# Kernel optimization log

Hardware: AMD Instinct MI355X
Metric: run time of the kernel (lower is better)

Reference implementation:

```python
"""Hybrid decoder trunk: 4 post-norm (DeepNorm) layers with macaron SwiGLU channel mixing.

Even layers: RG-LRU (Griffin) and sliding-window GQA with attention sinks run as parallel
head groups behind one combined input projection and one output projection.
Odd layers: gated linear attention (GLA, chunked) with a low-rank forget gate.
Input  x: (BATCH, SEQ, D_MODEL) float32.  Output: (BATCH, SEQ, D_MODEL).
"""
import math
import jax, jax.numpy as jnp
from jax import lax

D_MODEL = 2048
BATCH = 2
SEQ = 4096
DEPTH = 4

LRU_WIDTH = D_MODEL // 2
LRU_HEADS = 16
LRU_BLOCK = LRU_WIDTH // LRU_HEADS
CONV_WIDTH = 4
LRU_C = 8.0
SWA_HEAD_DIM = 64
SWA_Q_HEADS = (D_MODEL // 2) // SWA_HEAD_DIM
SWA_KV_HEADS = 2
SWA_GROUP = SWA_Q_HEADS // SWA_KV_HEADS
WINDOW = 128
QBLOCK = 128
REL_BUCKETS = 32
REL_MAX_DIST = 128
GLA_HEADS = 4
GLA_DK = D_MODEL // 2
GLA_DV = D_MODEL
GLA_HK = GLA_DK // GLA_HEADS
GLA_HV = GLA_DV // GLA_HEADS
GLA_RANK = 16
GLA_TAU = 16.0
GLA_CHUNK = 64
D_FF = 5632
DN_ALPHA = (2.0 * DEPTH) ** 0.25
DN_BETA = (8.0 * DEPTH) ** -0.25
LN_EPS = 1e-5
RMS_EPS = 1e-6

N_EVEN = (DEPTH + 1) // 2
N_ODD = DEPTH // 2
SWA_Q_W = SWA_Q_HEADS * SWA_HEAD_DIM
SWA_KV_W = SWA_KV_HEADS * SWA_HEAD_DIM
EVEN_IN = 2 * LRU_WIDTH + SWA_Q_W + 2 * SWA_KV_W
EVEN_MIX = LRU_WIDTH + SWA_Q_W
ODD_IN = 2 * GLA_DK + 2 * GLA_DV + GLA_RANK


def layer_norm(x, g, b):
    xf = x.astype(jnp.float32)
    mu = jnp.mean(xf, -1, keepdims=True)
    var = jnp.mean(jnp.square(xf - mu), -1, keepdims=True)
    y = (xf - mu) * lax.rsqrt(var + LN_EPS) * g.astype(jnp.float32) + b.astype(jnp.float32)
    return y.astype(x.dtype)


def swiglu(x, w_gate, w_up, w_down):
    return (jax.nn.silu(x @ w_gate) * (x @ w_up)) @ w_down


def causal_conv(x, w, b):
    y = lax.conv_general_dilated(x, w[:, None, :], window_strides=(1,),
                                 padding=[(CONV_WIDTH - 1, 0)],
                                 dimension_numbers=('NWC', 'WIO', 'NWC'),
                                 feature_group_count=x.shape[-1])
    return y + b


def _lin_combine(c1, c2):
    a1, b1 = c1
    a2, b2 = c2
    return a1 * a2, a2 * b1 + b2


def rg_lru(xc, wa, ba, wx, bx, lam):
    B, T, W = xc.shape
    f32 = jnp.float32
    xf = xc.astype(f32)
    xb = xf.reshape(B, T, LRU_HEADS, LRU_BLOCK)
    r = jax.nn.sigmoid(jnp.einsum('bthi,hij->bthj', xb, wa.astype(f32)).reshape(B, T, W) + ba.astype(f32))
    i = jax.nn.sigmoid(jnp.einsum('bthi,hij->bthj', xb, wx.astype(f32)).reshape(B, T, W) + bx.astype(f32))
    log_a = -LRU_C * r * jax.nn.softplus(-lam.astype(f32))
    a = jnp.exp(log_a)
    u = jnp.sqrt(-jnp.expm1(2.0 * log_a)) * (i * xf)
    _, h = lax.associative_scan(_lin_combine, (a, u), axis=1)
    return h.astype(xc.dtype)


def t5_bucket(dist):
    max_exact = REL_BUCKETS // 2
    d = jnp.maximum(dist, 0)
    large = max_exact + (jnp.log(jnp.maximum(d, 1).astype(jnp.float32) / max_exact)
                         / math.log(REL_MAX_DIST / max_exact) * (REL_BUCKETS - max_exact)).astype(jnp.int32)
    large = jnp.minimum(large, REL_BUCKETS - 1)
    return jnp.where(d < max_exact, d, large)


def swa_attention(q, k, v, sinks, rel_bias):
    B, T, _ = q.shape
    nb = T // QBLOCK
    f32 = jnp.float32
    qb = q.astype(f32).reshape(B, nb, QBLOCK, SWA_KV_HEADS, SWA_GROUP, SWA_HEAD_DIM)
    def band(t):
        tp = jnp.pad(t.astype(f32), ((0, 0), (QBLOCK, 0), (0, 0)))
        tp = tp.reshape(B, nb + 1, QBLOCK, SWA_KV_HEADS, SWA_HEAD_DIM)
        return jnp.concatenate([tp[:, :-1], tp[:, 1:]], axis=2)
    kb, vb = band(k), band(v)
    s = jnp.einsum('bnqhgd,bnkhd->bnhgqk', qb, kb) * (SWA_HEAD_DIM ** -0.5)
    qi = jnp.arange(QBLOCK)[:, None]
    kj = jnp.arange(2 * QBLOCK)[None, :]
    dist = qi + QBLOCK - kj
    bias = rel_bias.astype(f32)[t5_bucket(dist)]
    bias = jnp.transpose(bias, (2, 0, 1)).reshape(SWA_KV_HEADS, SWA_GROUP, QBLOCK, 2 * QBLOCK)
    key_abs = jnp.arange(nb)[:, None, None] * QBLOCK + kj[None] - QBLOCK
    mask = (dist >= 0)[None] & (dist < WINDOW)[None] & (key_abs >= 0)
    s = jnp.where(mask[None, :, None, None], s + bias, -jnp.inf)
    sink = sinks.astype(f32).reshape(SWA_KV_HEADS, SWA_GROUP)[:, :, None, None]
    m = jnp.maximum(jnp.max(s, -1, keepdims=True), sink)
    p = jnp.exp(s - m)
    p = p / (jnp.sum(p, -1, keepdims=True) + jnp.exp(sink - m))
    o = jnp.einsum('bnhgqk,bnkhd->bnqhgd', p, vb)
    return o.reshape(B, T, SWA_Q_W).astype(q.dtype)


def even_mixer(h, w_in, conv_w, conv_b, wa, ba, wx, bx, lam, sinks, w_out, rel_bias):
    proj = h @ w_in
    cuts = [LRU_WIDTH, 2 * LRU_WIDTH, 2 * LRU_WIDTH + SWA_Q_W, 2 * LRU_WIDTH + SWA_Q_W + SWA_KV_W]
    xa, ga, q, k, v = jnp.split(proj, cuts, axis=-1)
    ya = jax.nn.gelu(ga) * rg_lru(causal_conv(xa, conv_w, conv_b), wa, ba, wx, bx, lam)
    yb = swa_attention(q, k, v, sinks, rel_bias)
    return jnp.concatenate([ya, yb], axis=-1) @ w_out


def gla_chunked(q, k, v, log_g):
    B, T, H, dk = q.shape
    dv = v.shape[-1]
    nc = T // GLA_CHUNK
    f32 = jnp.float32
    def to_chunks(t):
        t = t.astype(f32).reshape(B, nc, GLA_CHUNK, H, t.shape[-1])
        return jnp.transpose(t, (1, 0, 3, 2, 4))
    causal = jnp.tril(jnp.ones((GLA_CHUNK, GLA_CHUNK), bool))
    def step(S, inp):
        qc, kc, vc, gc = inp
        b = jnp.cumsum(gc, axis=2)
        o_inter = jnp.einsum('bhcd,bhde->bhce', qc * jnp.exp(b), S)
        diff = b[:, :, :, None, :] - b[:, :, None, :, :]
        decay = jnp.exp(jnp.where(causal[:, :, None], diff, -jnp.inf))
        A = jnp.einsum('bhtd,bhsd,bhtsd->bhts', qc, kc, decay)
        o_intra = jnp.einsum('bhts,bhse->bhte', A, vc)
        b_last = b[:, :, -1:, :]
        S = jnp.exp(b_last[:, :, 0, :])[..., None] * S + \
            jnp.einsum('bhcd,bhce->bhde', kc * jnp.exp(b_last - b), vc)
        return S, o_inter + o_intra
    S0 = jnp.zeros((B, H, dk, dv), f32)
    _, o = lax.scan(step, S0, (to_chunks(q) * (dk ** -0.5), to_chunks(k), to_chunks(v), to_chunks(log_g)))
    return jnp.transpose(o, (1, 0, 3, 2, 4)).reshape(B, T, H, dv)


def odd_mixer(h, w_in, w_alpha2, b_alpha, norm_g, w_out):
    B, T, _ = h.shape
    proj = h @ w_in
    cuts = [GLA_DK, 2 * GLA_DK, 2 * GLA_DK + GLA_DV, 2 * GLA_DK + 2 * GLA_DV]
    q, k, v, r, a_lr = jnp.split(proj, cuts, axis=-1)
    alpha_logit = (a_lr @ w_alpha2 + b_alpha).astype(jnp.float32)
    log_g = jax.nn.log_sigmoid(alpha_logit) / GLA_TAU
    o = gla_chunked(q.reshape(B, T, GLA_HEADS, GLA_HK), k.reshape(B, T, GLA_HEADS, GLA_HK),
                    v.reshape(B, T, GLA_HEADS, GLA_HV), log_g.reshape(B, T, GLA_HEADS, GLA_HK))
    o = o * lax.rsqrt(jnp.mean(jnp.square(o), -1, keepdims=True) + RMS_EPS) * norm_g.astype(jnp.float32)
    o = o.reshape(B, T, GLA_DV).astype(h.dtype) * jax.nn.silu(r)
    return o @ w_out


def setup_inputs(seed: int = 0) -> dict:
    key = jax.random.key(seed)
    ks = jax.random.split(key, 24)
    f32 = jnp.float32
    def nrm(k, shape, scale):
        return jax.random.normal(k, shape, f32) * scale
    u = jax.random.uniform(ks[10], (N_EVEN, LRU_WIDTH), f32, 0.9, 0.999)
    s = u ** (1.0 / LRU_C)
    lru_lambda = jnp.log(s / (1.0 - s))
    return {
        "x": nrm(ks[0], (BATCH, SEQ, D_MODEL), 1.0),
        "ffn_w_gate": nrm(ks[1], (DEPTH, 2, D_MODEL, D_FF), D_MODEL ** -0.5),
        "ffn_w_up": nrm(ks[2], (DEPTH, 2, D_MODEL, D_FF), D_MODEL ** -0.5),
        "ffn_w_down": nrm(ks[3], (DEPTH, 2, D_FF, D_MODEL), DN_BETA * D_FF ** -0.5),
        "ln_g": 1.0 + nrm(ks[4], (DEPTH, 3, D_MODEL), 0.02),
        "ln_b": nrm(ks[5], (DEPTH, 3, D_MODEL), 0.02),
        "even_w_in": nrm(ks[6], (N_EVEN, D_MODEL, EVEN_IN), D_MODEL ** -0.5),
        "conv_w": nrm(ks[7], (N_EVEN, CONV_WIDTH, LRU_WIDTH), CONV_WIDTH ** -0.5),
        "conv_b": nrm(ks[8], (N_EVEN, LRU_WIDTH), 0.02),
        "lru_wa": nrm(ks[9], (N_EVEN, LRU_HEADS, LRU_BLOCK, LRU_BLOCK), LRU_BLOCK ** -0.5),
        "lru_ba": nrm(ks[11], (N_EVEN, LRU_WIDTH), 0.02),
        "lru_wx": nrm(ks[12], (N_EVEN, LRU_HEADS, LRU_BLOCK, LRU_BLOCK), LRU_BLOCK ** -0.5),
        "lru_bx": nrm(ks[13], (N_EVEN, LRU_WIDTH), 0.02),
        "lru_lambda": lru_lambda,
        "swa_sinks": nrm(ks[14], (N_EVEN, SWA_Q_HEADS), 1.0),
        "even_w_out": nrm(ks[15], (N_EVEN, EVEN_MIX, D_MODEL), DN_BETA * EVEN_MIX ** -0.5),
        "rel_bias": nrm(ks[16], (REL_BUCKETS, SWA_Q_HEADS), 0.5),
        "odd_w_in": nrm(ks[17], (N_ODD, D_MODEL, ODD_IN), D_MODEL ** -0.5),
        "gla_w_alpha2": nrm(ks[18], (N_ODD, GLA_RANK, GLA_DK), GLA_RANK ** -0.5),
        "gla_b_alpha": nrm(ks[19], (N_ODD, GLA_DK), 0.02),
        "gla_norm_g": 1.0 + nrm(ks[20], (N_ODD, GLA_HV), 0.02),
        "odd_w_out": nrm(ks[21], (N_ODD, GLA_DV, D_MODEL), DN_BETA * GLA_DV ** -0.5),
    }


def reference(x, ffn_w_gate, ffn_w_up, ffn_w_down, ln_g, ln_b, even_w_in, conv_w, conv_b,
              lru_wa, lru_ba, lru_wx, lru_bx, lru_lambda, swa_sinks, even_w_out, rel_bias,
              odd_w_in, gla_w_alpha2, gla_b_alpha, gla_norm_g, odd_w_out):
    for l in range(DEPTH):
        ff = swiglu(x, ffn_w_gate[l, 0], ffn_w_up[l, 0], ffn_w_down[l, 0])
        x = layer_norm(DN_ALPHA * x + 0.5 * ff, ln_g[l, 0], ln_b[l, 0])
        j = l // 2
        if l % 2 == 0:
            mix = even_mixer(x, even_w_in[j], conv_w[j], conv_b[j], lru_wa[j], lru_ba[j],
                             lru_wx[j], lru_bx[j], lru_lambda[j], swa_sinks[j], even_w_out[j], rel_bias)
        else:
            mix = odd_mixer(x, odd_w_in[j], gla_w_alpha2[j], gla_b_alpha[j], gla_norm_g[j], odd_w_out[j])
        x = layer_norm(DN_ALPHA * x + mix, ln_g[l, 1], ln_b[l, 1])
        ff = swiglu(x, ffn_w_gate[l, 1], ffn_w_up[l, 1], ffn_w_down[l, 1])
        x = layer_norm(DN_ALPHA * x + 0.5 * ff, ln_g[l, 2], ln_b[l, 2])
    return x
```

## Files before the change

### kernel.hip

```cpp
#include <hip/hip_runtime.h>
#include <cstdio>
#include <cstdint>
namespace pg8 {
#define PG8_LAS __attribute__((address_space(3)))
typedef unsigned short bf16_t;
typedef short bf16x8 __attribute__((ext_vector_type(8)));
typedef float f32x4 __attribute__((ext_vector_type(4)));
typedef unsigned u32x4 __attribute__((ext_vector_type(4)));
constexpr int BM = 256, BK = 64, HALF = 128, HTB = HALF * BK * 2  , STAGE_BYTES = 8 * HTB, NXCD = 8, WGM = 8;

__host__ __device__ __forceinline__ int lds_byte(int r, int c) { const int st = (r >> 4) * 2 + (c >> 5), rr = r & 15, cc = c & 31, ob = rr * 64 + cc * 2; return st * 1024 + (ob ^ (((ob >> 9) & 1) << 5)); }
__host__ __device__ __forceinline__ void stage_rc(int b, int& R, int& C) { const int st = b / 1024, sb = b % 1024, swz = sb ^ (((sb >> 9) & 1) << 5); R = (st >> 1) * 16 + swz / 64; C = (st & 1) * 32 + (swz % 64) / 2; }
__host__ __device__ __forceinline__ int perm32(int rho) { const int n = rho >> 4, i = rho & 15; return 8 * (i >> 2) + 4 * n + (i & 3); }

struct Unit { int pm, pn; };
struct Gemm { const bf16_t* A; const bf16_t* Bt; int M, N, K; };

struct StaticOrder {
    int nM, nN, nwg, G, c;
    __host__ __device__ void init(int M, int N, int G_, int c_) { nM = M / BM; nN = N / BM; nwg = nM * nN; G = G_; c = c_; }
    __host__ __device__ bool next(int i, Unit& u) const {
        const long L = (long)i * G + c; if (L >= nwg) return false;
        int wgid = (int)L; { const int q = nwg / NXCD, r = nwg % NXCD, xcd = wgid % NXCD, off = wgid / NXCD; wgid = (xcd < r ? xcd * (q + 1) : r * (q + 1) + (xcd - r) * q) + off; }
        const int nig = WGM * nN, gid = wgid / nig, fm = gid * WGM, gsz = (nM - fm) < WGM ? (nM - fm) : WGM;
// ... 144 lines not shown
            PG8_STAGE(PG8_SB(1, 1), b3 + hstep, voffB);
            PG8_WAIT_V(6); PG8_BAR; PG8_MMA(1, 1, At, B1); PG8_BAR;
            }
        }
        if constexpr (ALIGN_EPI) { if (wr == 0) PG8_BAR; }
        if constexpr (!Epi::AFTER_DRAIN) { E(acc, cur, wr, wc, fr, fq); S.done(cur); }
        if (!has_next) break;
#pragma unroll
        for (int a = 0; a < 2; ++a)
#pragma unroll
            for (int b = 0; b < 2; ++b)
#pragma unroll
                for (int m = 0; m < 4; ++m)
#pragma unroll
                    for (int n = 0; n < 2; ++n) acc[a][b][m][n] = (f32x4){0.f, 0.f, 0.f, 0.f};
        cur = nxt; cA = nA; cB = nB; ++ui;
        if constexpr (ALIGN_EPI) { if (wr == 1) PG8_BAR; }
    }
    PG8_WAIT_V(0);
    if constexpr (!ALIGN_EPI) { if (wr == 0) PG8_BAR; }
    PG8_BAR;
    if constexpr (Epi::AFTER_DRAIN) { E.fused(acc, cur, wr, wc, fr, fq, lds, wid, lane); S.done(cur); }
#undef PG8_SA
#undef PG8_SB
#undef PG8_STAGE
#undef PG8_LDA
#undef PG8_LDB
#undef PG8_MMA
#undef PG8_WAIT_V
#undef PG8_WAIT_L
#undef PG8_BAR
#undef PG8_SCHED
}
}
#ifndef PG8_SP2
#define PG8_SP2 true
#endif
#ifndef PG8_ALIGN
#define PG8_ALIGN true
#endif
#ifndef REP_IN
#define REP_IN 1
#endif
#ifndef REP_OUT
#define REP_OUT 1
#endif
#ifndef REP_LN
#define REP_LN 1
#endif
#ifndef REP_P0
#define REP_P0 1
#endif
#ifndef MK_MULTI
#define MK_MULTI 0
#endif

constexpr int NWAVES = 8, NTHR = NWAVES * 64;
constexpr int BATCH = 2, T = 4096, D = 2048, M = BATCH * T, FF = 5632, DEPTH = 4;
constexpr int LRU_W = 1024, EVEN_IN = 3328, ODD_IN = 6160, ODD_N = 6144;
constexpr int GLA_DK = 1024, GLA_DV = 2048, GLA_HK = 256, GLA_HV = 512;
constexpr float DN_ALPHA = 1.6817928305074290f;
constexpr float LN_EPS = 1e-5f, RMS_EPS = 1e-6f;
constexpr int NSUB = 12, SLOTS = 6, NPHASE = 1 + NSUB * SLOTS;

constexpr size_t MiB = 1u << 20;
constexpr size_t WS_CTL = 0, CTL_ZERO_BYTES = 1 * MiB;
constexpr size_t WS_WGU = 1 * MiB, SZ_WGU = 44 * MiB;
constexpr size_t WS_WD = WS_WGU + 8 * SZ_WGU, SZ_WD = 22 * MiB;
constexpr size_t WS_WEIN = WS_WD + 8 * SZ_WD, SZ_WEIN = 13 * MiB;
constexpr size_t WS_WEOUT = WS_WEIN + 2 * SZ_WEIN, SZ_WOUT = 8 * MiB;
constexpr size_t WS_WOIN = WS_WEOUT + 2 * SZ_WOUT, SZ_WOIN = 24 * MiB;
constexpr size_t WS_WOOUT = WS_WOIN + 2 * SZ_WOIN;
constexpr size_t WS_X = WS_WOOUT + 2 * SZ_WOUT;
constexpr size_t WS_Y = WS_X + 64 * MiB;
constexpr size_t WS_XB = WS_Y + 64 * MiB;
constexpr size_t WS_H = WS_XB + 32 * MiB;
constexpr size_t WS_PROJ = WS_H + 88 * MiB;
constexpr size_t WS_MIX = WS_PROJ + 96 * MiB;
constexpr size_t WS_S0 = WS_MIX + 32 * MiB;
constexpr size_t WS_LRU_A = WS_S0, WS_LRU_U = WS_S0 + 32 * MiB, WS_LRU_SUM = WS_S0 + 64 * MiB;
constexpr size_t WS_GLA_ALR = WS_S0, WS_GLA_G = WS_S0 + 1 * MiB, WS_GLA_O = WS_S0 + 33 * MiB;
constexpr size_t WS_GLA_QT = WS_S0 + 97 * MiB, WS_GLA_KT = WS_GLA_QT + 16 * MiB, WS_GLA_VT = WS_GLA_KT + 16 * MiB, WS_GLA_AI = WS_GLA_VT + 32 * MiB, WS_GLA_GAM = WS_GLA_AI + 4 * MiB;
constexpr size_t WS_WALR = WS_GLA_GAM + 1 * MiB;
constexpr size_t WS_END = WS_WALR + 1 * MiB;
constexpr int CW_TMO = 0, CW_CODE = 1, CW_BAR = 4096;

constexpr int RING_OFF = 0, RING_BYTES = 131072;
constexpr int LDSCTL_OFF = RING_BYTES, MISC_OFF = LDSCTL_OFF + 320, SCR_OFF = LDSCTL_OFF + 512;
constexpr int LDS_BYTES = 147456;

#define GAS __attribute__((address_space(1)))
#define LAS __attribute__((address_space(3)))
typedef unsigned short bf16;
typedef unsigned v4u __attribute__((ext_vector_type(4)));
typedef unsigned v2u __attribute__((ext_vector_type(2)));
typedef float f32x4 __attribute__((ext_vector_type(4)));
typedef GAS unsigned gu32;
#define RLX_AGENT __ATOMIC_RELAXED, __HIP_MEMORY_SCOPE_AGENT
#define LDS_WAIT() asm volatile("s_waitcnt lgkmcnt(0)" ::: "memory")
#define VM_WAIT() asm volatile("s_waitcnt vmcnt(0)" ::: "memory")
__device__ __forceinline__ unsigned f2bf(float f) { unsigned u = __builtin_bit_cast(unsigned, f); return (u + 0x7fffu + ((u >> 16) & 1u)) >> 16; }
__device__ __forceinline__ unsigned pk2(float lo, float hi) { return f2bf(lo) | (f2bf(hi) << 16); }
__device__ __forceinline__ float bflo(unsigned w) { return __builtin_bit_cast(float, w << 16); }
__device__ __forceinline__ float bfhi(unsigned w) { return __builtin_bit_cast(float, w & 0xffff0000u); }
__device__ __forceinline__ float bf2f(bf16 b) { return __builtin_bit_cast(float, (unsigned)b << 16); }
__device__ __forceinline__ float sigmoid_f(float x) { return 1.0f / (1.0f + __expf(-x)); }

#define XB_TMO      128
#define XB_XCNT(j)  (256  + 64 * (j))
#define XB_XSUB(j)  (1280 + 64 * (j))
#define XB_XGEN(j)  (2304 + 64 * (j))
#define XB_TOP      3328
#define XB_TOPGEN   3392
#define XCD_BAR_WORDS 3456
#define XB_SPIN_CAP (1u << 18)

__device__ __forceinline__ unsigned xb_ld(unsigned* p)              { return __hip_atomic_load(p, __ATOMIC_RELAXED, __HIP_MEMORY_SCOPE_AGENT); }
__device__ __forceinline__ unsigned xb_add(unsigned* p, unsigned v) { return __hip_atomic_fetch_add(p, v, __ATOMIC_RELAXED, __HIP_MEMORY_SCOPE_AGENT); }
__device__ __forceinline__ unsigned xb_xcc_id() { return (unsigned)__builtin_amdgcn_s_getreg((3 << 11) | 20) & 0xFu; }
#define XB_SPIN(cond, bar) do { unsigned _sp = 0; while (cond) { __builtin_amdgcn_s_sleep(1); \
    if ((++_sp & 255u) == 0u) { if (xb_ld(&(bar)[XB_TMO])) break; if (_sp > XB_SPIN_CAP) { atomicAdd(&(bar)[XB_TMO], 1u); break; } } } } while (0)

struct XcdBarrier {
    unsigned* bar; unsigned x;
    volatile LAS unsigned* st;
};

__device__ __forceinline__ XcdBarrier xcd_barrier_post(unsigned* bar, volatile LAS unsigned* st) {
    XcdBarrier b; b.bar = bar; b.x = xb_xcc_id(); b.st = st;
    if (threadIdx.x == 0) (void)xb_add(&bar[XB_XCNT(b.x)], 1u);
    return b;
}
__device__ __forceinline__ void xcd_barrier_complete(unsigned* bar, unsigned x, unsigned& nloc, unsigned& nx) {
    const unsigned G = gridDim.x * gridDim.y * gridDim.z;
    unsigned sum, cnt, mine, sp = 0u;
    for (;;) {
        sum = 0u; cnt = 0u; mine = 0u;
#pragma unroll
        for (unsigned j = 0; j < 16; ++j) { const unsigned c = xb_ld(&bar[XB_XCNT(j)]); sum += c; cnt += (c > 0u) ? 1u : 0u; mine = (j == x) ? c : mine; }
        if (sum == G) break;
        __builtin_amdgcn_s_sleep(1);
        if ((++sp & 255u) == 0u) { if (xb_ld(&bar[XB_TMO])) break; if (sp > XB_SPIN_CAP) { atomicAdd(&bar[XB_TMO], 1u); break; } }
    }
    nloc = mine > 0u ? mine : 1u; nx = cnt > 0u ? cnt : 1u;
}

__device__ __forceinline__ void xcd_barrier(const XcdBarrier& b) {
    asm volatile("s_waitcnt vmcnt(0)" ::: "memory");
    __syncthreads();
    if (threadIdx.x == 0) {
        unsigned* bar = b.bar;
        __builtin_amdgcn_s_waitcnt(0);
        unsigned nloc = b.st[0], nx = b.st[1];
        if (nloc == 0u) { xcd_barrier_complete(bar, b.x, nloc, nx); b.st[0] = nloc; b.st[1] = nx; }
        const unsigned old = xb_add(&bar[XB_XSUB(b.x)], 1u);
        const unsigned gen = old / nloc;
        if (old + 1u == (gen + 1u) * nloc) {
            __builtin_amdgcn_fence(__ATOMIC_RELEASE, "agent");
            asm volatile("s_waitcnt vmcnt(0)" ::: "memory");
            const unsigned og = xb_add(&bar[XB_TOP], 1u);
            const unsigned tg = og / nx;
            if (og + 1u == (tg + 1u) * nx) xb_add(&bar[XB_TOPGEN], 1u);
            else XB_SPIN(xb_ld(&bar[XB_TOPGEN]) == tg, bar);
            __builtin_amdgcn_fence(__ATOMIC_ACQUIRE, "agent");
            xb_add(&bar[XB_XGEN(b.x)], 1u);
            asm volatile("s_waitcnt vmcnt(0)" ::: "memory");
        } else {
// ... 306 lines not shown
    bf16* QT = (bf16*)(F.ws + WS_GLA_QT); bf16* KT = (bf16*)(F.ws + WS_GLA_KT); bf16* VT = (bf16*)(F.ws + WS_GLA_VT); bf16* AI = (bf16*)(F.ws + WS_GLA_AI); float* GAM = (float*)(F.ws + WS_GLA_GAM);
    const bf16* WALR = (const bf16*)(F.ws + WS_WALR) + (size_t)j * 16 * D;
    const float* w2 = F.gla_w_alpha2 + (size_t)j * 16 * GLA_DK; const float* bal = F.gla_b_alpha + (size_t)j * GLA_DK;
    const int tid = F.tid, lane = F.lane, w = F.wave, g = lane >> 4, fr = lane & 15;
    for (int unit = blockIdx.x; unit < 512; unit += F.G) {
        const int c = unit & 63, h = (unit >> 6) & 3, b = unit >> 8, u = (b * 4 + h) * 64 + c; const size_t m0 = (size_t)b * T + c * 64;
        __syncthreads();
#pragma unroll
        for (int i = 0; i < 8; ++i) { const int idx = tid + NTHR * i, row = idx >> 6, c16 = idx & 63;
            *(LAS v4u*)(vts + row * 520 + c16 * 8) = *(const GAS v4u*)(PROJ + (m0 + row) * ODD_N + 2048 + h * 512 + c16 * 8); }
        __syncthreads();
#pragma unroll
        for (int i = 0; i < 8; ++i) { const int idx = tid + NTHR * i, e = idx >> 3, sg = idx & 7; const LAS bf16* s = vts + (sg * 8) * 520 + e;
            v4u o; o.x = (unsigned)s[0] | ((unsigned)s[520] << 16); o.y = (unsigned)s[2 * 520] | ((unsigned)s[3 * 520] << 16); o.z = (unsigned)s[4 * 520] | ((unsigned)s[5 * 520] << 16); o.w = (unsigned)s[6 * 520] | ((unsigned)s[7 * 520] << 16);
            *(GAS v4u*)(VT + ((size_t)u * 512 + e) * 64 + sg * 8) = o; }
        __syncthreads();
        { f32x4 acc[4];
#pragma unroll
          for (int rt = 0; rt < 4; ++rt) acc[rt] = (f32x4){0.f, 0.f, 0.f, 0.f};
#pragma unroll
          for (int ks = 0; ks < 8; ++ks) { const int kk = 256 * w + 32 * ks + 8 * g;
              const bf16x8 bfr = *(const GAS bf16x8*)(WALR + (size_t)fr * D + kk);
#pragma unroll
              for (int rt = 0; rt < 4; ++rt) { const bf16x8 afr = *(const GAS bf16x8*)(XB + (m0 + 16 * rt + fr) * D + kk); acc[rt] = MFMA16(afr, bfr, acc[rt]); } }
#pragma unroll
          for (int rt = 0; rt < 4; ++rt)
#pragma unroll
              for (int r = 0; r < 4; ++r) part[w * 1024 + (16 * rt + 4 * g + r) * 16 + fr] = acc[rt][r]; }
        __syncthreads();
#pragma unroll
        for (int i = 0; i < 2; ++i) { const int idx = tid + NTHR * i; float s = 0.f;
#pragma unroll
            for (int ww = 0; ww < 8; ++ww) s += part[ww * 1024 + idx];
            alr[idx] = s; }
        __syncthreads();
        {
            const int d = tid & 255, hf = tid >> 8, hd = h * 256 + d;
            float w2c[16];
#pragma unroll
            for (int r = 0; r < 16; ++r) w2c[r] = w2[r * GLA_DK + hd];
            const float bias = bal[hd];
#define GLA_LOGDECAY(t_, out_) do { float lg_ = bias; \
                _Pragma("unroll") for (int r4 = 0; r4 < 4; ++r4) { const f32x4 av = *(const LAS f32x4*)(alr + (t_) * 16 + r4 * 4); lg_ += av.x * w2c[r4 * 4] + av.y * w2c[r4 * 4 + 1] + av.z * w2c[r4 * 4 + 2] + av.w * w2c[r4 * 4 + 3]; } \
                out_ = log_sigmoid_fast(lg_) * (1.0f / 16.0f); } while (0)
            float run = 0.f;
#pragma unroll 4
            for (int i = 0; i < 32; ++i) { float ls; GLA_LOGDECAY(32 * hf + i, ls); run += ls; }
            tot[hf * 256 + d] = run;
            __syncthreads();
            const float blast = tot[d] + tot[256 + d];
            run = hf ? tot[d] : 0.f;
            if (hf == 0) *(GAS float*)(GAM + (size_t)u * 256 + d) = __expf(blast);
            const int x = d & 31, pos = 8 * ((x & 15) >> 2) + (x & 3) + ((x >> 4) << 2);
            const GAS bf16* pq = (const GAS bf16*)(PROJ + (m0 + 32 * hf) * ODD_N + hd);
            GAS bf16* qdst = (GAS bf16*)(QT + (m0 + 32 * hf) * GLA_DK + h * 256 + (d & ~31) + pos);
            GAS bf16* kdst = (GAS bf16*)(KT + ((size_t)u * 256 + d) * 64 + 32 * hf);
#pragma unroll 1
            for (int q4 = 0; q4 < 4; ++q4) { unsigned kh[4];
#pragma unroll
                for (int i8 = 0; i8 < 8; ++i8) { const int i = 8 * q4 + i8, t = 32 * hf + i; float ls; GLA_LOGDECAY(t, ls); run += ls;
                    const float qv = bf2f(pq[(size_t)i * ODD_N]), kv = bf2f(pq[(size_t)i * ODD_N + 1024]);
                    const unsigned bq = f2bf(qv * __expf(run) * (1.0f / 16.0f));
                    qt[t * 264 + d] = (bf16)bq; kb[t * 264 + d] = (bf16)f2bf(kv * __expf(-run));
                    qdst[(size_t)i * GLA_DK] = (bf16)bq;
                    const unsigned kq = f2bf(kv * __expf(blast - run));
                    if (i8 & 1) kh[i8 >> 1] |= kq << 16; else kh[i8 >> 1] = kq; }
                *(GAS v4u*)(kdst + 8 * q4) = (v4u){kh[0], kh[1], kh[2], kh[3]}; }
#undef GLA_LOGDECAY
        }
        __syncthreads();
#pragma unroll
        for (int q2 = 0; q2 < 2; ++q2) { const int ti = 2 * w + q2, ttile = ti >> 2, stile = ti & 3;
            f32x4 acc = (f32x4){0.f, 0.f, 0.f, 0.f};
            if (stile <= ttile) {
#pragma unroll
                for (int ks = 0; ks < 8; ++ks) { const bf16x8 a = *(const LAS bf16x8*)(kb + (16 * stile + fr) * 264 + 32 * ks + 8 * g), bq = *(const LAS bf16x8*)(qt + (16 * ttile + fr) * 264 + 32 * ks + 8 * g);
                    acc = MFMA16(a, bq, acc); } }
            const int t = 16 * ttile + fr, s0 = 16 * stile + 4 * g;
            v2u o; o.x = pk2(s0 <= t ? acc[0] : 0.f, s0 + 1 <= t ? acc[1] : 0.f); o.y = pk2(s0 + 2 <= t ? acc[2] : 0.f, s0 + 3 <= t ? acc[3] : 0.f);
            *(GAS v2u*)(AI + ((size_t)u * 64 + t) * 64 + s0) = o; }
    }
    __syncthreads();
}
__device__ __forceinline__ void gla_seq_phase(Frame& F) {
    LAS v4u* sbuf = (LAS v4u*)(F.lds + RING_OFF);
    const bf16* QT = (const bf16*)(F.ws + WS_GLA_QT); const bf16* KT = (const bf16*)(F.ws + WS_GLA_KT); const bf16* VT = (const bf16*)(F.ws + WS_GLA_VT); const bf16* AI = (const bf16*)(F.ws + WS_GLA_AI);
    const float* GAM = (const float*)(F.ws + WS_GLA_GAM); float* O = (float*)(F.ws + WS_GLA_O);
    const int lane = F.lane, w = F.wave, g = lane >> 4, fr = lane & 15, tt = w & 3, eo = w >> 2;
    for (int task = blockIdx.x; task < 128; task += F.G) {
        const int es = task & 15, h = (task >> 4) & 3, b = task >> 6, e0 = es * 32; const size_t u0 = (size_t)(b * 4 + h) * 64;
        const bf16* KTb = KT + (u0 * 256 + 32 * w + fr) * 64 + 8 * g;
        const bf16* VTb = VT + (u0 * 512 + e0 + fr) * 64 + 8 * g;
        const float* GMb = GAM + u0 * 256 + 32 * w + 4 * g;
        const bf16* AIb = AI + (u0 * 64 + 16 * tt + fr) * 64 + 8 * g;
        const bf16* QTb = QT + ((size_t)b * T + 16 * tt + fr) * GLA_DK + h * 256 + 8 * g;
        float* Ob = O + ((size_t)b * T + 16 * tt + 4 * g) * GLA_DV + h * 512 + e0 + 16 * eo + fr;
        f32x4 S[2][2];
#pragma unroll
        for (int dt = 0; dt < 2; ++dt)
#pragma unroll
            for (int en = 0; en < 2; ++en) S[dt][en] = (f32x4){0.f, 0.f, 0.f, 0.f};
        bf16x8 kt[2][2], vt[2][2], ai[2], qf[8]; f32x4 gm[2];
#define GLA_LOAD_A(KT_, VT_, GM_, AI_, c_) do { \
        _Pragma("unroll") for (int dt = 0; dt < 2; ++dt) { GM_[dt] = *(const GAS f32x4*)(GMb + (size_t)(c_) * 256 + dt * 16); \
            _Pragma("unroll") for (int k2 = 0; k2 < 2; ++k2) { KT_[dt][k2] = *(const GAS bf16x8*)(KTb + (size_t)(c_) * 16384 + dt * 1024 + k2 * 32); VT_[dt][k2] = *(const GAS bf16x8*)(VTb + (size_t)(c_) * 32768 + dt * 1024 + k2 * 32); } } \
        _Pragma("unroll") for (int k2 = 0; k2 < 2; ++k2) AI_[k2] = *(const GAS bf16x8*)(AIb + (size_t)(c_) * 4096 + k2 * 32); } while (0)
#define GLA_LOAD_Q(c_) do { _Pragma("unroll") for (int ks = 0; ks < 8; ++ks) qf[ks] = *(const GAS bf16x8*)(QTb + (size_t)(c_) * 65536 + ks * 32); } while (0)
        GLA_LOAD_A(kt, vt, gm, ai, 0); GLA_LOAD_Q(0);
        for (int c = 0; c < 64; ++c) {
            LAS v4u* sb = sbuf + (c & 1) * 1024;
#pragma unroll
            for (int en = 0; en < 2; ++en) { v4u p; p.x = pg8::cvt_pk_bf16(S[0][en][0], S[0][en][1]); p.y = pg8::cvt_pk_bf16(S[0][en][2], S[0][en][3]); p.z = pg8::cvt_pk_bf16(S[1][en][0], S[1][en][1]); p.w = pg8::cvt_pk_bf16(S[1][en][2], S[1][en][3]);
                sb[(w * 2 + en) * 64 + lane] = p; }
            bf16x8 nkt[2][2], nvt[2][2], nai[2]; f32x4 ngm[2];
            const int cn = c + 1 < 64 ? c + 1 : c;
            GLA_LOAD_A(nkt, nvt, ngm, nai, cn);
            __syncthreads();
            f32x4 o = (f32x4){0.f, 0.f, 0.f, 0.f};
#pragma unroll
            for (int ks = 0; ks < 8; ++ks) { const v4u sv = sb[(ks * 2 + eo) * 64 + lane]; o = MFMA16(qf[ks], __builtin_bit_cast(bf16x8, sv), o); }
#pragma unroll
            for (int k2 = 0; k2 < 2; ++k2) o = MFMA16(ai[k2], vt[eo][k2], o);
            { float* op = Ob + (size_t)c * 131072;
#pragma unroll
              for (int r = 0; r < 4; ++r) op[(size_t)r * GLA_DV] = o[r]; }
            GLA_LOAD_Q(cn);
#pragma unroll
            for (int dt = 0; dt < 2; ++dt)
#pragma unroll
                for (int en = 0; en < 2; ++en) { f32x4 s = S[dt][en] * gm[dt];
#pragma unroll
                    for (int k2 = 0; k2 < 2; ++k2) s = MFMA16(kt[dt][k2], vt[en][k2], s);
                    S[dt][en] = s; }
#pragma unroll
            for (int dt = 0; dt < 2; ++dt) { gm[dt] = ngm[dt];
#pragma unroll
                for (int k2 = 0; k2 < 2; ++k2) { kt[dt][k2] = nkt[dt][k2]; vt[dt][k2] = nvt[dt][k2]; } }
            ai[0] = nai[0]; ai[1] = nai[1];
        }
#undef GLA_LOAD_A
#undef GLA_LOAD_Q
        __syncthreads();
    }
}

__host__ __device__ inline bool phase_active(int p) {
    if (p == 0) return true;
    const int s = (p - 1) / SLOTS, k = (p - 1) % SLOTS, l = s / 3, kind = s % 3;
    if (k == 0 || k == 4 || k == 5) return true;
    if (kind != 1) return false;
    if ((l & 1) == 0) return k == 1 || k == 2;
    return true;
}
struct Args { const float* in[22]; float* out; unsigned char* ws; int ph_lo, ph_hi; };
__global__ void __launch_bounds__(NTHR, 2) mk_fwd(Args args) {
    extern __shared__ __attribute__((aligned(16))) unsigned char lds[];
    Frame F;
    F.lds = (LAS unsigned char*)lds;
    F.MISC = (volatile LAS unsigned*)(F.lds + MISC_OFF);
    F.tid = threadIdx.x; F.lane = F.tid & 63; F.wave = __builtin_amdgcn_readfirstlane(F.tid >> 6);
    F.G = gridDim.x; { const int bx = blockIdx.x; F.vcu = (F.G % 8 == 0) ? (bx % 8) * (F.G / 8) + bx / 8 : bx; }
    F.ws = args.ws; F.ctl = (gu32*)(args.ws + WS_CTL); F.out = args.out;
    F.xin = args.in[0]; F.w_gate = args.in[1]; F.w_up = args.in[2]; F.w_down = args.in[3]; F.ln_g = args.in[4]; F.ln_b = args.in[5]; F.even_w_in = args.in[6]; F.conv_w = args.in[7]; F.conv_b = args.in[8];
    F.lru_wa = args.in[9]; F.lru_ba = args.in[10]; F.lru_wx = args.in[11]; F.lru_bx = args.in[12]; F.lru_lambda = args.in[13]; F.swa_sinks = args.in[14]; F.even_w_out = args.in[15]; F.rel_bias = args.in[16];
    F.odd_w_in = args.in[17]; F.gla_w_alpha2 = args.in[18]; F.gla_b_alpha = args.in[19]; F.gla_norm_g = args.in[20]; F.odd_w_out = args.in[21];
    for (int u = F.tid; u < (LDS_BYTES - LDSCTL_OFF) / 4; u += NTHR) ((LAS unsigned*)(F.lds + LDSCTL_OFF))[u] = 0u;
    __syncthreads();
#if MK_MULTI
#define GRID_BAR() do { } while (0)
#else
    XcdBarrier bar = xcd_barrier_post((unsigned*)(F.ctl + CW_BAR), F.MISC + 8);
#define GRID_BAR() xcd_barrier(bar)
#endif
    const int lo = args.ph_lo, hi = args.ph_hi;
#define IN(k) (lo <= (k) && (k) < hi)
#define REFRESH() do { int t_ = threadIdx.x; asm volatile("" : "+v"(t_)); F.tid = t_; F.lane = t_ & 63; F.wave = __builtin_amdgcn_readfirstlane(t_ >> 6); unsigned char* w_ = args.ws; asm volatile("" : "+s"(w_)); F.ws = w_; } while (0)
#define SEAM(k) do { if ((k) + 1 < hi) GRID_BAR(); } while (0)
#define X ((float*)(F.ws + WS_X))
#define Y ((float*)(F.ws + WS_Y))
#define XB ((bf16*)(F.ws + WS_XB))
#define H ((bf16*)(F.ws + WS_H))
#define PROJ ((bf16*)(F.ws + WS_PROJ))
#define MIX ((bf16*)(F.ws + WS_MIX))

    for (int rep_ = 0; rep_ < REP_P0; ++rep_)
    if (IN(0)) { REFRESH(); p0_prologue(F); SEAM(0); }

    for (int s = 0; s < NSUB; ++s) {
        const int l = s / 3, kind = s % 3, j = l >> 1, pb = 1 + s * SLOTS, odd = l & 1;
        const int fi = l * 2 + (kind == 2 ? 1 : 0);
        for (int rep_ = 0; rep_ < REP_IN; ++rep_)
        if (IN(pb + 0)) {
            REFRESH();
            if (kind != 1) {
                pg8::Gemm g{XB, (const bf16*)(F.ws + WS_WGU + (size_t)fi * SZ_WGU), M, 2 * FF, D}; pg8::StaticOrder S; S.init(M, 2 * FF, F.G, (int)blockIdx.x);
                pg8::EpiSwiGLU E{H, FF};
                pg8::gemm_phase<pg8::EpiSwiGLU, pg8::StaticOrder, PG8_ALIGN, PG8_SP2>(F.lds + RING_OFF, g, S, E);
            } else {
                const int N = odd ? ODD_N : EVEN_IN;
                const bf16* Wt = odd ? (const bf16*)(F.ws + WS_WOIN + (size_t)j * SZ_WOIN) : (const bf16*)(F.ws + WS_WEIN + (size_t)j * SZ_WEIN);
                pg8::Gemm g{XB, Wt, M, N, D}; pg8::StaticOrder S; S.init(M, N, F.G, (int)blockIdx.x);
                pg8::EpiPlainBf16 E{PROJ, N};
                pg8::gemm_phase<pg8::EpiPlainBf16, pg8::StaticOrder, PG8_ALIGN, PG8_SP2>(F.lds + RING_OFF, g, S, E);
            }
            SEAM(pb + 0);
        }
        if (kind == 1) {
            if (!odd) {
                if (IN(pb + 1)) { REFRESH(); lru_local_phase(F, j); REFRESH(); swa_phase(F, j); SEAM(pb + 1); }
#ifdef DUP_EVEN1
                if (IN(pb + 1)) { REFRESH(); lru_local_phase(F, j); SEAM(pb + 1); }
#endif
#ifdef DUP_EVEN2
                if (IN(pb + 1)) { REFRESH(); swa_phase(F, j); SEAM(pb + 1); }
#endif
                if (IN(pb + 2)) { REFRESH(); lru_fix_phase(F); SEAM(pb + 2); }
#ifdef DUP_EVEN3
                if (IN(pb + 2)) { REFRESH(); lru_fix_phase(F); SEAM(pb + 2); }
#endif
            } else {
                if (IN(pb + 1)) { REFRESH(); gla_pre_phase(F, j); SEAM(pb + 1); }
#ifdef DUP_ODD1
                if (IN(pb + 1)) { REFRESH(); gla_pre_phase(F, j); SEAM(pb + 1); }
#endif
                if (IN(pb + 2)) { REFRESH(); gla_seq_phase(F); SEAM(pb + 2); }
#ifdef DUP_ODD2
                if (IN(pb + 2)) { REFRESH(); gla_seq_phase(F); SEAM(pb + 2); }
#endif
                if (IN(pb + 3)) { REFRESH(); gla_post_phase(F, j); SEAM(pb + 3); }
            }
        }
        for (int rep_ = 0; rep_ < REP_OUT; ++rep_)
        if (IN(pb + 4)) {
            REFRESH();
            const bf16* A = kind != 1 ? H : MIX; const int K = kind != 1 ? FF : D;
            const bf16* Wt = kind != 1 ? (const bf16*)(F.ws + WS_WD + (size_t)fi * SZ_WD) : (odd ? (const bf16*)(F.ws + WS_WOOUT + (size_t)j * SZ_WOUT) : (const bf16*)(F.ws + WS_WEOUT + (size_t)j * SZ_WOUT));
            pg8::Gemm g{A, Wt, M, D, K}; pg8::StaticOrder S; S.init(M, D, F.G, (int)blockIdx.x);
            pg8::EpiResid E{s == 0 ? F.xin : X, Y, D, DN_ALPHA, kind != 1 ? 0.5f : 1.0f};
            pg8::gemm_phase<pg8::EpiResid, pg8::StaticOrder, PG8_ALIGN, PG8_SP2>(F.lds + RING_OFF, g, S, E);
            SEAM(pb + 4);
        }
        for (int rep_ = 0; rep_ < REP_LN; ++rep_)
        if (IN(pb + 5)) {
            REFRESH();
            ln_phase(F, Y, F.ln_g + (size_t)(l * 3 + kind) * D, F.ln_b + (size_t)(l * 3 + kind) * D, s == NSUB - 1 ? F.out : X, XB);
            SEAM(pb + 5);
        }
    }
#undef IN
#undef SEAM
#undef X
#undef Y
#undef XB
#undef H
#undef PROJ
#undef MIX
}

extern "C" void kernel_launch(void* const* d_in, const int* in_sizes, int n_in, void* d_out, int out_size, void* d_ws, size_t ws_size, hipStream_t stream) {
    static int grid = 0;
    if (grid == 0) {
        if (n_in != 22 || in_sizes[0] != M * D || out_size != M * D || ws_size < WS_END) { fprintf(stderr, "kernel_launch: unexpected shapes (n_in %d, in0 %d, out %d, ws %zu < %zu); nothing launched\n", n_in, n_in > 0 ? in_sizes[0] : -1, out_size, ws_size, (size_t)WS_END); grid = -1; return; }
        int dev = 0, cus = 0, per_cu = 0;
        if (hipGetDevice(&dev) != hipSuccess || hipDeviceGetAttribute(&cus, hipDeviceAttributeMultiprocessorCount, dev) != hipSuccess) { grid = -1; return; }
        if (hipFuncSetAttribute((const void*)mk_fwd, hipFuncAttributeMaxDynamicSharedMemorySize, LDS_BYTES) != hipSuccess) { fprintf(stderr, "kernel_launch: hipFuncSetAttribute failed\n"); grid = -1; return; }
        if (hipOccupancyMaxActiveBlocksPerMultiprocessor(&per_cu, (const void*)mk_fwd, NTHR, LDS_BYTES) != hipSuccess || per_cu < 1) { fprintf(stderr, "kernel_launch: occupancy query says %d blocks per CU\n", per_cu); }
        (void)hipGetLastError();
        grid = cus;
    }
    if (grid < 0) return;
    (void)hipMemsetAsync((char*)d_ws + WS_CTL, 0, CTL_ZERO_BYTES, stream);
    Args a{};
    for (int i = 0; i < 22; ++i) a.in[i] = (const float*)d_in[i];
    a.out = (float*)d_out; a.ws = (unsigned char*)d_ws;
#if MK_MULTI
    for (int p = 0; p < NPHASE; ++p) { if (!phase_active(p)) continue; a.ph_lo = p; a.ph_hi = p + 1; hipLaunchKernelGGL(mk_fwd, dim3(grid), dim3(NTHR), LDS_BYTES, stream, a); }
#else
    a.ph_lo = 0; a.ph_hi = NPHASE; hipLaunchKernelGGL(mk_fwd, dim3(grid), dim3(NTHR), LDS_BYTES, stream, a);
#endif
    const hipError_t le = hipPeekAtLastError();
    if (le != hipSuccess) fprintf(stderr, "kernel_launch: launch failed: %s\n", hipGetErrorName(le));
}
```

Baseline: 7.759 ms.

## Split GLA sequential phase into state-chain pass and parallel per-chunk output pass

Replaces the GLA sequential phase, which computed the recurrent state and the chunk outputs together, with two phases. The first runs only the state recurrence, one wave per (batch, head, key-slice, value-slice) task, and writes every chunk's bf16 state to a new 128 MiB workspace buffer. The second computes each chunk's output in parallel across 512 units from the stored states, the queries and the intra-chunk attention, and fuses the RMS norm and swish gating that gla_post_phase used to apply. This removes the per-chunk block barrier and exposes much more parallelism than the old 128 tasks, at the cost of extra global memory traffic for writing and re-reading the states.

```diff
diff --git a/kernel.hip b/kernel.hip
--- a/kernel.hip
+++ b/kernel.hip
@@ -250,7 +250,8 @@
 constexpr size_t WS_GLA_ALR = WS_S0, WS_GLA_G = WS_S0 + 1 * MiB, WS_GLA_O = WS_S0 + 33 * MiB;
 constexpr size_t WS_GLA_QT = WS_S0 + 97 * MiB, WS_GLA_KT = WS_GLA_QT + 16 * MiB, WS_GLA_VT = WS_GLA_KT + 16 * MiB, WS_GLA_AI = WS_GLA_VT + 32 * MiB, WS_GLA_GAM = WS_GLA_AI + 4 * MiB;
 constexpr size_t WS_WALR = WS_GLA_GAM + 1 * MiB;
-constexpr size_t WS_END = WS_WALR + 1 * MiB;
+constexpr size_t WS_GLA_SS = WS_WALR + 1 * MiB;
+constexpr size_t WS_END = WS_GLA_SS + 128 * MiB;
 constexpr int CW_TMO = 0, CW_CODE = 1, CW_BAR = 4096;
 
 constexpr int RING_OFF = 0, RING_BYTES = 131072;
@@ -723,64 +724,102 @@
     }
     __syncthreads();
 }
-__device__ __forceinline__ void gla_seq_phase(Frame& F) {
-    LAS v4u* sbuf = (LAS v4u*)(F.lds + RING_OFF);
-    const bf16* QT = (const bf16*)(F.ws + WS_GLA_QT); const bf16* KT = (const bf16*)(F.ws + WS_GLA_KT); const bf16* VT = (const bf16*)(F.ws + WS_GLA_VT); const bf16* AI = (const bf16*)(F.ws + WS_GLA_AI);
-    const float* GAM = (const float*)(F.ws + WS_GLA_GAM); float* O = (float*)(F.ws + WS_GLA_O);
-    const int lane = F.lane, w = F.wave, g = lane >> 4, fr = lane & 15, tt = w & 3, eo = w >> 2;
-    for (int task = blockIdx.x; task < 128; task += F.G) {
-        const int es = task & 15, h = (task >> 4) & 3, b = task >> 6, e0 = es * 32; const size_t u0 = (size_t)(b * 4 + h) * 64;
-        const bf16* KTb = KT + (u0 * 256 + 32 * w + fr) * 64 + 8 * g;
-        const bf16* VTb = VT + (u0 * 512 + e0 + fr) * 64 + 8 * g;
-        const float* GMb = GAM + u0 * 256 + 32 * w + 4 * g;
-        const bf16* AIb = AI + (u0 * 64 + 16 * tt + fr) * 64 + 8 * g;
-        const bf16* QTb = QT + ((size_t)b * T + 16 * tt + fr) * GLA_DK + h * 256 + 8 * g;
-        float* Ob = O + ((size_t)b * T + 16 * tt + 4 * g) * GLA_DV + h * 512 + e0 + 16 * eo + fr;
+__device__ __forceinline__ void gla_chain_phase(Frame& F) {
+    const bf16* KT = (const bf16*)(F.ws + WS_GLA_KT); const bf16* VT = (const bf16*)(F.ws + WS_GLA_VT); const float* GAM = (const float*)(F.ws + WS_GLA_GAM); v4u* SS = (v4u*)(F.ws + WS_GLA_SS);
+    const int lane = F.lane, w = F.wave, g = lane >> 4, fr = lane & 15;
+    if (w < 4)
+    for (int task = blockIdx.x * 4 + w; task < 1024; task += F.G * 4) {
+        const int ep = task & 15, ks = (task >> 4) & 7, h = (task >> 7) & 3, b = task >> 9, e0 = ep * 32; const size_t u0 = (size_t)(b * 4 + h) * 64;
+        const GAS bf16* KTb = (const GAS bf16*)(KT + (u0 * 256 + 32 * ks + fr) * 64 + 8 * g);
+        const GAS bf16* VTb = (const GAS bf16*)(VT + (u0 * 512 + e0 + fr) * 64 + 8 * g);
+        const GAS float* GMb = (const GAS float*)(GAM + u0 * 256 + 32 * ks + 4 * g);
+        GAS v4u* SSb = (GAS v4u*)(SS + ((u0 * 8 + ks) * 32 + ep * 2) * 64 + lane);
         f32x4 S[2][2];
 #pragma unroll
         for (int dt = 0; dt < 2; ++dt)
 #pragma unroll
             for (int en = 0; en < 2; ++en) S[dt][en] = (f32x4){0.f, 0.f, 0.f, 0.f};
-        bf16x8 kt[2][2], vt[2][2], ai[2], qf[8]; f32x4 gm[2];
-#define GLA_LOAD_A(KT_, VT_, GM_, AI_, c_) do { \
-        _Pragma("unroll") for (int dt = 0; dt < 2; ++dt) { GM_[dt] = *(const GAS f32x4*)(GMb + (size_t)(c_) * 256 + dt * 16); \
-            _Pragma("unroll") for (int k2 = 0; k2 < 2; ++k2) { KT_[dt][k2] = *(const GAS bf16x8*)(KTb + (size_t)(c_) * 16384 + dt * 1024 + k2 * 32); VT_[dt][k2] = *(const GAS bf16x8*)(VTb + (size_t)(c_) * 32768 + dt * 1024 + k2 * 32); } } \
-        _Pragma("unroll") for (int k2 = 0; k2 < 2; ++k2) AI_[k2] = *(const GAS bf16x8*)(AIb + (size_t)(c_) * 4096 + k2 * 32); } while (0)
-#define GLA_LOAD_Q(c_) do { _Pragma("unroll") for (int ks = 0; ks < 8; ++ks) qf[ks] = *(const GAS bf16x8*)(QTb + (size_t)(c_) * 65536 + ks * 32); } while (0)
-        GLA_LOAD_A(kt, vt, gm, ai, 0); GLA_LOAD_Q(0);
-        for (int c = 0; c < 64; ++c) {
-            LAS v4u* sb = sbuf + (c & 1) * 1024;
-#pragma unroll
-            for (int en = 0; en < 2; ++en) { v4u p; p.x = pg8::cvt_pk_bf16(S[0][en][0], S[0][en][1]); p.y = pg8::cvt_pk_bf16(S[0][en][2], S[0][en][3]); p.z = pg8::cvt_pk_bf16(S[1][en][0], S[1][en][1]); p.w = pg8::cvt_pk_bf16(S[1][en][2], S[1][en][3]);
-                sb[(w * 2 + en) * 64 + lane] = p; }
-            bf16x8 nkt[2][2], nvt[2][2], nai[2]; f32x4 ngm[2];
-            const int cn = c + 1 < 64 ? c + 1 : c;
-            GLA_LOAD_A(nkt, nvt, ngm, nai, cn);
-            __syncthreads();
-            f32x4 o = (f32x4){0.f, 0.f, 0.f, 0.f};
-#pragma unroll
-            for (int ks = 0; ks < 8; ++ks) { const v4u sv = sb[(ks * 2 + eo) * 64 + lane]; o = MFMA16(qf[ks], __builtin_bit_cast(bf16x8, sv), o); }
-#pragma unroll
-            for (int k2 = 0; k2 < 2; ++k2) o = MFMA16(ai[k2], vt[eo][k2], o);
-            { float* op = Ob + (size_t)c * 131072;
-#pragma unroll
-              for (int r = 0; r < 4; ++r) op[(size_t)r * GLA_DV] = o[r]; }
-            GLA_LOAD_Q(cn);
-#pragma unroll
-            for (int dt = 0; dt < 2; ++dt)
-#pragma unroll
-                for (int en = 0; en < 2; ++en) { f32x4 s = S[dt][en] * gm[dt];
-#pragma unroll
-                    for (int k2 = 0; k2 < 2; ++k2) s = MFMA16(kt[dt][k2], vt[en][k2], s);
-                    S[dt][en] = s; }
-#pragma unroll
-            for (int dt = 0; dt < 2; ++dt) { gm[dt] = ngm[dt];
-#pragma unroll
-                for (int k2 = 0; k2 < 2; ++k2) { kt[dt][k2] = nkt[dt][k2]; vt[dt][k2] = nvt[dt][k2]; } }
-            ai[0] = nai[0]; ai[1] = nai[1];
-        }
-#undef GLA_LOAD_A
-#undef GLA_LOAD_Q
+        bf16x8 kt[4][2][2], vt[4][2][2]; f32x4 gm[4][2];
+#define GLA_CLOAD(i_, c_) do { \
+        _Pragma("unroll") for (int dt = 0; dt < 2; ++dt) { gm[i_][dt] = *(const GAS f32x4*)(GMb + (size_t)(c_) * 256 + dt * 16); \
+            _Pragma("unroll") for (int k2 = 0; k2 < 2; ++k2) { kt[i_][dt][k2] = *(const GAS bf16x8*)(KTb + (size_t)(c_) * 16384 + dt * 1024 + k2 * 32); vt[i_][dt][k2] = *(const GAS bf16x8*)(VTb + (size_t)(c_) * 32768 + dt * 1024 + k2 * 32); } } } while (0)
+        GLA_CLOAD(0, 0); GLA_CLOAD(1, 1); GLA_CLOAD(2, 2); GLA_CLOAD(3, 3);
+        for (int c0 = 0; c0 < 64; c0 += 4) {
+#pragma unroll
+            for (int i = 0; i < 4; ++i) { const int c = c0 + i;
+#pragma unroll
+                for (int en = 0; en < 2; ++en) { v4u p; p.x = pg8::cvt_pk_bf16(S[0][en][0], S[0][en][1]); p.y = pg8::cvt_pk_bf16(S[0][en][2], S[0][en][3]); p.z = pg8::cvt_pk_bf16(S[1][en][0], S[1][en][1]); p.w = pg8::cvt_pk_bf16(S[1][en][2], S[1][en][3]);
+                    SSb[(size_t)c * 16384 + en * 64] = p; }
+#pragma unroll
+                for (int dt = 0; dt < 2; ++dt)
+#pragma unroll
+                    for (int en = 0; en < 2; ++en) { f32x4 s = S[dt][en] * gm[i][dt];
+                        s = MFMA16(kt[i][dt][0], vt[i][en][0], s); s = MFMA16(kt[i][dt][1], vt[i][en][1], s); S[dt][en] = s; }
+                const int cn = c + 4 < 64 ? c + 4 : 63;
+                GLA_CLOAD(i, cn);
+            }
+        }
+#undef GLA_CLOAD
+    }
+}
+__device__ __forceinline__ void gla_out_phase(Frame& F, int j) {
+    LAS float* red = (LAS float*)(F.lds + RING_OFF);
+    LAS float* rsl = red + 512;
+    const bf16* PROJ = (const bf16*)(F.ws + WS_PROJ); bf16* MIX = (bf16*)(F.ws + WS_MIX);
+    const bf16* QT = (const bf16*)(F.ws + WS_GLA_QT); const bf16* VT = (const bf16*)(F.ws + WS_GLA_VT); const bf16* AI = (const bf16*)(F.ws + WS_GLA_AI); const v4u* SS = (const v4u*)(F.ws + WS_GLA_SS);
+    const float* ng = F.gla_norm_g + (size_t)j * GLA_HV;
+    const int tid = F.tid, lane = F.lane, w = F.wave, g = lane >> 4, fr = lane & 15;
+    for (int unit = blockIdx.x; unit < 512; unit += F.G) {
+        const int c = unit & 63, h = (unit >> 6) & 3, b = unit >> 8; const size_t u = (size_t)(b * 4 + h) * 64 + c, m0 = (size_t)b * T + c * 64;
+        f32x4 acc[4][4];
+#pragma unroll
+        for (int tt = 0; tt < 4; ++tt)
+#pragma unroll
+            for (int n = 0; n < 4; ++n) acc[tt][n] = (f32x4){0.f, 0.f, 0.f, 0.f};
+        const GAS v4u* SSb = (const GAS v4u*)(SS + (u * 8 * 32 + 4 * w) * 64 + lane);
+        const GAS bf16* QTb = (const GAS bf16*)(QT + (m0 + fr) * GLA_DK + h * 256 + 8 * g);
+#pragma unroll 2
+        for (int ks = 0; ks < 8; ++ks) { bf16x8 sf[4], qf[4];
+#pragma unroll
+            for (int n = 0; n < 4; ++n) sf[n] = __builtin_bit_cast(bf16x8, SSb[ks * 2048 + n * 64]);
+#pragma unroll
+            for (int tt = 0; tt < 4; ++tt) qf[tt] = *(const GAS bf16x8*)(QTb + (size_t)tt * 16 * GLA_DK + ks * 32);
+#pragma unroll
+            for (int tt = 0; tt < 4; ++tt)
+#pragma unroll
+                for (int n = 0; n < 4; ++n) acc[tt][n] = MFMA16(sf[n], qf[tt], acc[tt][n]); }
+        { const GAS bf16* VTb = (const GAS bf16*)(VT + (u * 512 + 64 * w + fr) * 64 + 8 * g);
+          const GAS bf16* AIb = (const GAS bf16*)(AI + (u * 64 + fr) * 64 + 8 * g);
+#pragma unroll
+          for (int k2 = 0; k2 < 2; ++k2) { bf16x8 vf[4], af[4];
+#pragma unroll
+              for (int n = 0; n < 4; ++n) vf[n] = *(const GAS bf16x8*)(VTb + n * 1024 + k2 * 32);
+#pragma unroll
+              for (int tt = 0; tt < 4; ++tt) af[tt] = *(const GAS bf16x8*)(AIb + tt * 1024 + k2 * 32);
+#pragma unroll
+              for (int tt = 0; tt < 4; ++tt)
+#pragma unroll
+                  for (int n = 0; n < 4; ++n) acc[tt][n] = MFMA16(vf[n], af[tt], acc[tt][n]); } }
+#pragma unroll
+        for (int tt = 0; tt < 4; ++tt) { float ss = 0.f;
+#pragma unroll
+            for (int n = 0; n < 4; ++n) { const f32x4 a = acc[tt][n]; ss += (a[0] * a[0] + a[1] * a[1]) + (a[2] * a[2] + a[3] * a[3]); }
+            ss += __shfl_xor(ss, 16); ss += __shfl_xor(ss, 32);
+            if (g == 0) red[w * 64 + 16 * tt + fr] = ss; }
+        __syncthreads();
+        if (tid < 64) { float s = 0.f;
+#pragma unroll
+            for (int ww = 0; ww < 8; ++ww) s += red[ww * 64 + tid];
+            rsl[tid] = 1.0f / sqrtf(s * (1.0f / 512.0f) + RMS_EPS); }
+        __syncthreads();
+#pragma unroll
+        for (int tt = 0; tt < 4; ++tt) { const float rsv = rsl[16 * tt + fr]; const size_t m = m0 + 16 * tt + fr;
+#pragma unroll
+            for (int n = 0; n < 4; ++n) { const int e = 64 * w + 16 * n + 4 * g;
+                const f32x4 nv = *(const GAS f32x4*)(ng + e); const v2u rr = *(const GAS v2u*)(PROJ + m * ODD_N + 4096 + h * 512 + e);
+                const float r0 = bflo(rr.x), r1 = bfhi(rr.x), r2 = bflo(rr.y), r3 = bfhi(rr.y); const f32x4 a = acc[tt][n];
+                v2u o; o.x = pk2(a[0] * rsv * nv.x * (r0 * sigmoid_f(r0)), a[1] * rsv * nv.y * (r1 * sigmoid_f(r1))); o.y = pk2(a[2] * rsv * nv.z * (r2 * sigmoid_f(r2)), a[3] * rsv * nv.w * (r3 * sigmoid_f(r3)));
+                *(GAS v2u*)(MIX + m * D + h * 512 + e) = o; } }
         __syncthreads();
     }
 }
@@ -864,11 +903,14 @@
 #ifdef DUP_ODD1
                 if (IN(pb + 1)) { REFRESH(); gla_pre_phase(F, j); SEAM(pb + 1); }
 #endif
-                if (IN(pb + 2)) { REFRESH(); gla_seq_phase(F); SEAM(pb + 2); }
+                if (IN(pb + 2)) { REFRESH(); gla_chain_phase(F); SEAM(pb + 2); }
 #ifdef DUP_ODD2
-                if (IN(pb + 2)) { REFRESH(); gla_seq_phase(F); SEAM(pb + 2); }
-#endif
-                if (IN(pb + 3)) { REFRESH(); gla_post_phase(F, j); SEAM(pb + 3); }
+                if (IN(pb + 2)) { REFRESH(); gla_chain_phase(F); SEAM(pb + 2); }
+#endif
+                if (IN(pb + 3)) { REFRESH(); gla_out_phase(F, j); SEAM(pb + 3); }
+#ifdef DUP_ODD3
+                if (IN(pb + 3)) { REFRESH(); gla_out_phase(F, j); SEAM(pb + 3); }
+#endif
             }
         }
         for (int rep_ = 0; rep_ < REP_OUT; ++rep_)
```

Result: faster. 6.950 ms (-10.4%).
